# Performance work log

Measured on AMD Instinct MI355X. Metric: run time of the kernel, lower is better.

Reference implementation:

```python
"""Hybrid diffusion / flow-matching backbone layer (parallel head groups, Hymba style).

Inputs:  x (BATCH, SEQ, D_MODEL) noisy latent tokens on a grid of width GRID_W,
         c (BATCH, D_MODEL) timestep + pooled condition vector,
         ctx (BATCH, CTX_LEN, D_MODEL) context tokens (un-noised prefix, no positions),
         c_ctx (D_MODEL,) learned modulation vector for context tokens, plus all weights.
Output:  (BATCH, SEQ, D_MODEL) latent stream after DEPTH layers and a final RMSNorm.

Per layer (same weights for context and latent tokens):
  macaron half-step SwiGLU FFN -> token mixing [GQA head group | bidirectional mLSTM head group]
  -> macaron half-step SwiGLU FFN, every sub-layer pre-RMSNorm + adaLN (shift, scale, gate).
"""
import jax, jax.numpy as jnp
from jax import lax


D_MODEL = 2048
BATCH = 8
SEQ = 2048
DEPTH = 1

GRID_W = 64
CTX_LEN = 256
HEAD_DIM = 128
MIX_WIDTH = D_MODEL
ATT_HEADS = MIX_WIDTH // 2 // HEAD_DIM
KV_HEADS = ATT_HEADS // 4
GROUP = ATT_HEADS // KV_HEADS
M_HEADS = (MIX_WIDTH - ATT_HEADS * HEAD_DIM) // HEAD_DIM
ATT_Q_W = ATT_HEADS * HEAD_DIM
KV_W = KV_HEADS * HEAD_DIM
M_W = M_HEADS * HEAD_DIM
N_GATES = 4 * M_HEADS
PROJ_WIDTH = ATT_Q_W + 2 * KV_W + 4 * M_W + N_GATES
SPLIT_POINTS = (ATT_Q_W, ATT_Q_W + KV_W, ATT_Q_W + 2 * KV_W, ATT_Q_W + 2 * KV_W + 2 * M_W,
                ATT_Q_W + 2 * KV_W + 3 * M_W, ATT_Q_W + 2 * KV_W + 4 * M_W)
AXIS_DIM = HEAD_DIM // 2
ROPE_THETA = 10000.0
Q_BLOCK = 128
MLSTM_CHUNK = 64
CONV_K = 5
D_FF = 256 * ((8 * D_MODEL // 3 + 255) // 256)
N_MOD = 9
RMS_EPS = 1e-6


def rms_norm(x, g):
    xf = x.astype(jnp.float32)
    y = xf * lax.rsqrt(jnp.mean(xf * xf, axis=-1, keepdims=True) + RMS_EPS)
    return (y * g.astype(jnp.float32)).astype(x.dtype)


def adaln(x, g, mod, i):
    return rms_norm(x, g) * (1 + mod[:, i + 1, None, :]) + mod[:, i, None, :]


def half_step_ffn(x, mod, i, g, w_up, w_down):
    h = adaln(x, g, mod, i)
    a, b = jnp.split(h @ w_up, 2, axis=-1)
    return x + 0.5 * mod[:, i + 2, None, :] * ((jax.nn.silu(a) * b) @ w_down)


def axial_rope_tables(rows):
    row = jnp.repeat(jnp.arange(rows), GRID_W).astype(jnp.float32)
    col = jnp.tile(jnp.arange(GRID_W), rows).astype(jnp.float32)
    inv = jnp.power(ROPE_THETA, -jnp.arange(0, AXIS_DIM, 2, dtype=jnp.float32) / AXIS_DIM)
    ang_r = row[:, None] * inv[None, :]
    ang_c = col[:, None] * inv[None, :]
    return (jnp.cos(ang_r), jnp.sin(ang_r), jnp.cos(ang_c), jnp.sin(ang_c))


def rotate_half(x, cos, sin):
    x1, x2 = jnp.split(x, 2, axis=-1)
    c, s = cos[:, None, :], sin[:, None, :]
    return jnp.concatenate([x1 * c - x2 * s, x2 * c + x1 * s], axis=-1)


def apply_axial_rope(x, rope):
    cr, sr, cc, sc = rope
    xr, xcol = jnp.split(x.astype(jnp.float32), 2, axis=-1)
    return jnp.concatenate([rotate_half(xr, cr, sr), rotate_half(xcol, cc, sc)], axis=-1).astype(x.dtype)


def short_conv(x, w, b):
    y = lax.conv_general_dilated(x, w[:, None, :].astype(x.dtype), window_strides=(1,),
                                 padding=[(CONV_K // 2, CONV_K // 2)],
                                 dimension_numbers=('NWC', 'WIO', 'NWC'),
                                 feature_group_count=x.shape[-1])
    return y + b


def mixer_projections(h, w_in, q_gain, k_gain, conv_w, conv_b, gate_b, rope):
    B, T, _ = h.shape
    aq, ak, av, mqk, mv, mo, gt = jnp.split(h @ w_in, SPLIT_POINTS, axis=-1)
    aq = rms_norm(aq.reshape(B, T, ATT_HEADS, HEAD_DIM), q_gain)
    ak = rms_norm(ak.reshape(B, T, KV_HEADS, HEAD_DIM), k_gain)
    if rope is not None:
        aq = apply_axial_rope(aq, rope)
        ak = apply_axial_rope(ak, rope)
    av = av.reshape(B, T, KV_HEADS, HEAD_DIM)
    mq, mk = jnp.split(jax.nn.silu(short_conv(mqk, conv_w, conv_b)), 2, axis=-1)
    mq = mq.reshape(B, T, M_HEADS, HEAD_DIM)
    mk = mk.reshape(B, T, M_HEADS, HEAD_DIM) * HEAD_DIM ** -0.5
    mv = mv.reshape(B, T, M_HEADS, HEAD_DIM)
    mo = jax.nn.sigmoid(mo)
    gt = (gt.astype(jnp.float32) + gate_b.astype(jnp.float32)).reshape(B, T, 4, M_HEADS)
    ig_f = gt[:, :, 0]
    lf_f = jax.nn.log_sigmoid(gt[:, :, 1])
    ig_b = gt[:, :, 2]
    lf_b = jax.nn.log_sigmoid(gt[:, :, 3])
    return (aq, ak, av), (mq, mk, mv, mo, ig_f, lf_f, ig_b, lf_b)


def attend(q, k, v):
    s = jnp.einsum('bqhgd,bkhd->bhgqk', q, k, preferred_element_type=jnp.float32) * HEAD_DIM ** -0.5
    p = jax.nn.softmax(s, axis=-1).astype(v.dtype)
    return jnp.einsum('bhgqk,bkhd->bqhgd', p, v)


def latent_attention(q, k_all, v_all):
    B, T = q.shape[:2]
    qb = q.reshape(B, T // Q_BLOCK, Q_BLOCK, KV_HEADS, GROUP, HEAD_DIM).swapaxes(0, 1)
    out = lax.map(lambda blk: attend(blk, k_all, v_all), qb)
    return out.swapaxes(0, 1).reshape(B, T, ATT_Q_W)


def mlstm_chunk(carry, inp):
    C0, n0, m0 = carry
    q, k, v, ig, lf = inp
    L = q.shape[2]
    b = jnp.cumsum(lf, axis=-1)
    lower = jnp.tril(jnp.ones((L, L), dtype=bool))
    d_log = jnp.where(lower, b[..., :, None] - b[..., None, :] + ig[..., None, :], -jnp.inf)
    inter = b + m0[..., None]
    m = jnp.maximum(inter, jnp.max(d_log, axis=-1))
    s = jnp.einsum('bhld,bhsd->bhls', q, k) * jnp.exp(d_log - m[..., None])
    a = jnp.exp(inter - m)
    num = jnp.einsum('bhls,bhsd->bhld', s, v) + a[..., None] * jnp.einsum('bhld,bhde->bhle', q, C0)
    den = jnp.abs(jnp.sum(s, axis=-1) + a * jnp.einsum('bhld,bhd->bhl', q, n0))
    h = num / jnp.maximum(den, jnp.exp(-m))[..., None]
    g = b[..., -1:] - b + ig
    total = b[..., -1] + m0
    m_new = jnp.maximum(total, jnp.max(g, axis=-1))
    wg = jnp.exp(g - m_new[..., None])
    decay = jnp.exp(total - m_new)
    C_new = decay[..., None, None] * C0 + jnp.einsum('bhs,bhsd,bhse->bhde', wg, k, v)
    n_new = decay[..., None] * n0 + jnp.einsum('bhs,bhsd->bhd', wg, k)
    return (C_new, n_new, m_new), h


def mlstm_scan(q, k, v, ig, lf, state):
    B, T, H, d = q.shape
    nc = T // MLSTM_CHUNK

    def chunks(a):
        a = a.astype(jnp.float32).reshape((B, nc, MLSTM_CHUNK) + a.shape[2:])
        return jnp.moveaxis(jnp.moveaxis(a, 3, 2), 1, 0)

    state, h = lax.scan(mlstm_chunk, state, (chunks(q), chunks(k), chunks(v), chunks(ig), chunks(lf)))
    h = jnp.moveaxis(jnp.moveaxis(h, 0, 1), 2, 3).reshape(B, T, H, d)
    return h, state


def mlstm_bidir(q, k, v, ig_f, lf_f, ig_b, lf_b, s_f, s_b):
    h_f, s_f = mlstm_scan(q, k, v, ig_f, lf_f, s_f)
    flip = lambda a: jnp.flip(a, axis=1)
    h_b, s_b = mlstm_scan(flip(q), flip(k), flip(v), flip(ig_b), flip(lf_b), s_b)
    return (h_f + flip(h_b)).astype(q.dtype), s_f, s_b


def mixer_output(att, hm, mo, m_gain, w_out):
    B, T = att.shape[:2]
    hm = rms_norm(hm, m_gain.reshape(M_HEADS, HEAD_DIM)) * mo.reshape(B, T, M_HEADS, HEAD_DIM)
    return jnp.concatenate([att.reshape(B, T, ATT_Q_W), hm.reshape(B, T, M_W)], axis=-1) @ w_out


def setup_inputs(seed: int = 0) -> dict:
    key = jax.random.key(seed)
    ks = jax.random.split(key, 20)
    D = D_MODEL
    nrm = lambda k, shape, scale: jax.random.normal(k, shape, jnp.float32) * scale
    f_bias = jnp.linspace(3.0, 6.0, M_HEADS, dtype=jnp.float32)
    gate_sel = jnp.array([0.0, 1.0, 0.0, 1.0], jnp.float32)
    gate_b = (nrm(ks[16], (DEPTH, 4, M_HEADS), 0.1)
              + gate_sel[None, :, None] * f_bias[None, None, :]).reshape(DEPTH, N_GATES)
    return {
        'x': nrm(ks[0], (BATCH, SEQ, D), 1.0),
        'c': nrm(ks[1], (BATCH, D), 1.0),
        'ctx': nrm(ks[2], (BATCH, CTX_LEN, D), 1.0),
        'c_ctx': nrm(ks[3], (D,), 1.0),
        'w_mod': nrm(ks[4], (DEPTH, D, N_MOD * D), 0.5 * D ** -0.5),
        'b_mod': nrm(ks[5], (DEPTH, N_MOD * D), 0.02),
        'g_norm': 1.0 + nrm(ks[6], (DEPTH, 3, D), 0.02),
        'w_ffn1_up': nrm(ks[7], (DEPTH, D, 2 * D_FF), D ** -0.5),
        'w_ffn1_down': nrm(ks[8], (DEPTH, D_FF, D), D_FF ** -0.5),
        'w_ffn2_up': nrm(ks[9], (DEPTH, D, 2 * D_FF), D ** -0.5),
        'w_ffn2_down': nrm(ks[10], (DEPTH, D_FF, D), D_FF ** -0.5),
        'w_in': nrm(ks[11], (DEPTH, D, PROJ_WIDTH), D ** -0.5),
        'q_gain': 1.0 + nrm(ks[12], (DEPTH, HEAD_DIM), 0.02),
        'k_gain': 1.0 + nrm(ks[13], (DEPTH, HEAD_DIM), 0.02),
        'conv_w': nrm(ks[14], (DEPTH, CONV_K, 2 * M_W), CONV_K ** -0.5),
        'conv_b': nrm(ks[15], (DEPTH, 2 * M_W), 0.02),
        'gate_b': gate_b,
        'm_gain': 1.0 + nrm(ks[17], (DEPTH, M_W), 0.02),
        'w_out': nrm(ks[18], (DEPTH, MIX_WIDTH, D), MIX_WIDTH ** -0.5),
        'g_final': 1.0 + nrm(ks[19], (D,), 0.02),
    }


def reference(x, c, ctx, c_ctx, w_mod, b_mod, g_norm, w_ffn1_up, w_ffn1_down, w_ffn2_up, w_ffn2_down,
              w_in, q_gain, k_gain, conv_w, conv_b, gate_b, m_gain, w_out, g_final):
    B, T, _ = x.shape
    ROWS = T // GRID_W
    rope = axial_rope_tables(ROWS)
    silu_c = jax.nn.silu(c)
    silu_cc = jax.nn.silu(c_ctx)[None, :]
    zero_state = (jnp.zeros((B, M_HEADS, HEAD_DIM, HEAD_DIM), jnp.float32),
                  jnp.zeros((B, M_HEADS, HEAD_DIM), jnp.float32),
                  jnp.zeros((B, M_HEADS), jnp.float32))
    xl, xc = x, ctx
    for l in range(DEPTH):
        mod_l = (silu_c @ w_mod[l] + b_mod[l]).reshape(B, N_MOD, D_MODEL)
        mod_c = (silu_cc @ w_mod[l] + b_mod[l]).reshape(1, N_MOD, D_MODEL)
        xl = half_step_ffn(xl, mod_l, 0, g_norm[l, 0], w_ffn1_up[l], w_ffn1_down[l])
        xc = half_step_ffn(xc, mod_c, 0, g_norm[l, 0], w_ffn1_up[l], w_ffn1_down[l])
        hl = adaln(xl, g_norm[l, 1], mod_l, 3)
        hc = adaln(xc, g_norm[l, 1], mod_c, 3)
        mix = (w_in[l], q_gain[l], k_gain[l], conv_w[l], conv_b[l], gate_b[l])
        (aq_l, ak_l, av_l), m_l = mixer_projections(hl, *mix, rope)
        (aq_c, ak_c, av_c), m_c = mixer_projections(hc, *mix, None)
        hm_c, st_f, st_b = mlstm_bidir(*m_c[:3], *m_c[4:], zero_state, zero_state)
        hm_l, _, _ = mlstm_bidir(*m_l[:3], *m_l[4:], st_f, st_b)
        att_l = latent_attention(aq_l, jnp.concatenate([ak_c, ak_l], axis=1),
                                 jnp.concatenate([av_c, av_l], axis=1))
        xl = xl + mod_l[:, 5, None, :] * mixer_output(att_l, hm_l, m_l[3], m_gain[l], w_out[l])
        xl = half_step_ffn(xl, mod_l, 6, g_norm[l, 2], w_ffn2_up[l], w_ffn2_down[l])
        if l + 1 < DEPTH:
            Bc, Tc = aq_c.shape[:2]
            att_c = attend(aq_c.reshape(Bc, Tc, KV_HEADS, GROUP, HEAD_DIM), ak_c, av_c)
            xc = xc + mod_c[:, 5, None, :] * mixer_output(att_c, hm_c, m_c[3], m_gain[l], w_out[l])
            xc = half_step_ffn(xc, mod_c, 6, g_norm[l, 2], w_ffn2_up[l], w_ffn2_down[l])
    return rms_norm(xl, g_final)
```

## Files before the change

kernel.hip:

```cpp
#include <hip/hip_runtime.h>
#include <hip/hip_cooperative_groups.h>
#include <cstdio>
#include <cstdint>
namespace cg = cooperative_groups;

#define LAS __attribute__((address_space(3)))
typedef unsigned short bf16_t;
typedef short bf16x8 __attribute__((ext_vector_type(8)));
typedef short s16x4 __attribute__((ext_vector_type(4)));
typedef float f32x4 __attribute__((ext_vector_type(4)));
typedef float f32x16 __attribute__((ext_vector_type(16)));
typedef unsigned u32x4 __attribute__((ext_vector_type(4)));
typedef unsigned u32x2 __attribute__((ext_vector_type(2)));

#ifndef PHMASK
#define PHMASK 0x1fff
#endif
#define HAS(k) ((PHMASK >> (k)) & 1)
#ifndef DUPMASK
#define DUPMASK 0
#endif
#ifndef MK_MULTI
#define MK_MULTI 0
#endif

constexpr int DM = 2048, NB = 8, TL = 2048, TCX = 256, NLAT = NB * TL, NCTX = NB * TCX, MR = NLAT + NCTX;
constexpr int DFF = 5632, NUP = 2 * DFF, PW = 5664, PWP = 5888, NMOD = 9, MODW = NMOD * DM;
constexpr int SKV = TCX + TL;
constexpr float RMS_EPS = 1e-6f;
constexpr int NPH = 13;

constexpr size_t al256(size_t x) { return (x + 255) / 256 * 256; }
constexpr size_t WS_MOD = 0;
constexpr size_t WS_CTR = WS_MOD + (size_t)9 * MODW * 4;
constexpr size_t WS_BAR = WS_CTR + 256;
constexpr size_t WS_PCNT = al256(WS_BAR + 3456 * 4);
constexpr size_t WS_ROPE = WS_PCNT + (size_t)3 * 64 * 256;
constexpr size_t WS_WUP1 = al256(WS_ROPE + 4096 * 4);
constexpr size_t WS_WDN1 = WS_WUP1 + (size_t)NUP * DM * 2;
constexpr size_t WS_WIN = WS_WDN1 + (size_t)DM * DFF * 2;
constexpr size_t WS_WOUT = WS_WIN + (size_t)PWP * DM * 2;
constexpr size_t WS_WUP2 = WS_WOUT + (size_t)DM * DM * 2;
constexpr size_t WS_WDN2 = WS_WUP2 + (size_t)NUP * DM * 2;
constexpr size_t WS_H = WS_WDN2 + (size_t)DM * DFF * 2;
constexpr size_t WS_HID = WS_H + (size_t)MR * DM * 2;
constexpr size_t WS_Q = WS_HID;
constexpr size_t WS_K = WS_Q + (size_t)NLAT * 1024 * 2;
constexpr size_t WS_V = WS_K + (size_t)NB * SKV * 256 * 2;
constexpr size_t WS_MQK = WS_V + (size_t)NB * SKV * 256 * 2;
constexpr size_t WS_MV = WS_MQK + (size_t)MR * 2048 * 2;
constexpr size_t WS_MO = WS_MV + (size_t)MR * 1024 * 2;
constexpr size_t WS_GT = WS_MO + (size_t)NLAT * 1024 * 2;
constexpr size_t WS_PROJ_END = WS_GT + (size_t)MR * 32 * 4;
constexpr size_t WS_ATT = WS_HID + (size_t)MR * DFF * 2;
constexpr size_t WS_PART = WS_ATT;
constexpr size_t WS_XC = WS_ATT + (size_t)NLAT * 2048 * 2;
constexpr size_t WS_END = WS_XC + (size_t)NCTX * DM * 4;
static_assert(WS_PROJ_END <= WS_ATT, "projection outputs must fit in the hidden buffer");

constexpr int LDS_STAGE = 131072;
constexpr int LDS_RED = LDS_STAGE;
constexpr int LDS_CTL = LDS_STAGE + 8192;
constexpr int LDS_BYTES = LDS_CTL + 64;
constexpr int QS_LD = 136, JS_LD = 72;
constexpr int ML_QS = 0, ML_KS = ML_QS + 64 * QS_LD * 2, ML_KT = ML_KS + 64 * QS_LD * 2, ML_VT = ML_KT + 128 * 64 * 2, ML_PS = ML_VT + 144 * 64 * 2,
              ML_C0 = ML_PS + 64 * JS_LD * 2, ML_SC = ML_C0 + 144 * QS_LD * 2, ML_CW = ML_SC + 5 * 64 * 4, ML_CB = ML_CW + 5 * 256 * 4, ML_END = ML_CB + 256 * 4;
static_assert(ML_END <= LDS_BYTES, "mLSTM LDS");

struct Params {
    const float *x, *c, *ctx, *c_ctx, *w_mod, *b_mod, *g_norm, *w_up1, *w_dn1, *w_up2, *w_dn2, *w_in, *q_gain, *k_gain, *conv_w, *conv_b, *gate_b, *m_gain, *w_out, *g_final;
    float* out; unsigned char* ws; int ph_lo, ph_hi;
};

__device__ __forceinline__ int otid() { int t = threadIdx.x; asm volatile("" : "+v"(t)); return t; }
__device__ __forceinline__ unsigned cvt_pk_bf16(float lo, float hi) { unsigned r; asm volatile("v_cvt_pk_bf16_f32 %0, %1, %2" : "=v"(r) : "v"(lo), "v"(hi)); return r; }
__device__ __forceinline__ float bf2f(unsigned short v) { return __uint_as_float(((unsigned)v) << 16); }
__device__ __forceinline__ float silu_f(float x) { return x * __builtin_amdgcn_rcpf(1.0f + __expf(-x)); }
__device__ __forceinline__ float sigmoid_f(float x) { return __builtin_amdgcn_rcpf(1.0f + __expf(-x)); }
__device__ __forceinline__ float logsigmoid_f(float x) { return fminf(x, 0.f) - __logf(1.0f + __expf(-fabsf(x))); }

namespace pg8 {
constexpr int BM = 256, BK = 64, HALF = 128, HTB = HALF * BK * 2, NXCD = 8, WGM = 8;
__device__ __forceinline__ int lds_byte(int r, int c) { const int st = (r >> 4) * 2 + (c >> 5), rr = r & 15, cc = c & 31, ob = rr * 64 + cc * 2; return st * 1024 + (ob ^ (((ob >> 9) & 1) << 5)); }
__device__ __forceinline__ void stage_rc(int b, int& R, int& C) { const int st = b / 1024, sb = b % 1024, swz = sb ^ (((sb >> 9) & 1) << 5); R = (st >> 1) * 16 + swz / 64; C = (st & 1) * 32 + (swz % 64) / 2; }
__device__ __forceinline__ int perm32(int rho) { const int n = rho >> 4, i = rho & 15; return 8 * (i >> 2) + 4 * n + (i & 3); }
struct Unit { int pm, pn, ks; };
struct Gemm { const bf16_t* A; const bf16_t* Bt; int M, N, K, ld; };
struct StaticOrder {
    int nM, nN, nwg, G, c, pm0, nNr;
    __device__ void init(int M, int N, int G_, int c_, int pm0_ = 0, int ksplit = 1) { nM = M / BM; nNr = N / BM; nN = nNr * ksplit; nwg = nM * nN; G = G_; c = c_; pm0 = pm0_; }
    __device__ bool next(int i, Unit& u) const {
        const long L = (long)i * G + c; if (L >= nwg) return false;
        int wgid = (int)L; { const int q = nwg / NXCD, r = nwg % NXCD, xcd = wgid % NXCD, off = wgid / NXCD; wgid = (xcd < r ? xcd * (q + 1) : r * (q + 1) + (xcd - r) * q) + off; }
        const int nig = WGM * nN, gid = wgid / nig, fm = gid * WGM, gsz = (nM - fm) < WGM ? (nM - fm) : WGM;
        u.pm = pm0 + fm + ((wgid % nig) % gsz); const int pe = (wgid % nig) / gsz; u.pn = pe % nNr; u.ks = pe / nNr; return true;
    }
};

template <class Epi>
__device__ __forceinline__ void gemm_phase(LAS unsigned char* lds, const Gemm g, const StaticOrder& S, const Epi& E) {
    const int tid = otid(), wid = __builtin_amdgcn_readfirstlane(tid >> 6), lane = tid & 63, wr = wid >> 2, wc = wid & 3, fr = lane & 15, fq = lane >> 4;
    const int K = g.K, nt = K / BK;
    unsigned voffA[2], voffB[2];
#pragma unroll
    for (int i = 0; i < 2; ++i) { int R, C; stage_rc(tid * 16 + i * 8192, R, C); const int Rb = Epi::PERM ? ((R & ~31) + perm32(R & 31)) : R;
        voffA[i] = (unsigned)(R * g.ld + C) * 2u; voffB[i] = (unsigned)(Rb * g.ld + C) * 2u; }
    const size_t kstep = (size_t)(BK * 2);
    const size_t hstep = (size_t)HALF * g.ld * 2;
    const size_t ksB = (size_t)K * 2;
    const size_t tstep = 2 * hstep;
    const unsigned ldsw = (unsigned)wid * 1024u;
    const int aoff = lds_byte(wr * 64 + fr, fq * 8), boff = lds_byte(wc * 32 + fr, fq * 8);
#define PG8_SA(b, h) (((b) * 2 + (h)) * HTB)
#define PG8_SB(b, h) ((4 + (b) * 2 + (h)) * HTB)
#define PG8_STAGE(bufoff, gbase, voff) do { _Pragma("unroll") for (int _i = 0; _i < 2; ++_i) \
        __builtin_amdgcn_global_load_lds((const unsigned*)((const char*)(gbase) + (voff)[_i]), (LAS unsigned*)(lds + (bufoff) + ldsw + _i * 8192), 16, 0, 0); } while (0)
#define PG8_LDA(dst, b, h) do { _Pragma("unroll") for (int m = 0; m < 4; ++m) _Pragma("unroll") for (int k = 0; k < 2; ++k) dst[m][k] = *(const LAS bf16x8*)(lds + PG8_SA(b, h) + aoff + m * 2048 + k * 1024); } while (0)
#define PG8_LDB(dst, b, h) do { _Pragma("unroll") for (int n = 0; n < 2; ++n) _Pragma("unroll") for (int k = 0; k < 2; ++k) dst[n][k] = *(const LAS bf16x8*)(lds + PG8_SB(b, h) + boff + n * 2048 + k * 1024); } while (0)
#define PG8_MMA(ai, bj, At, Bt) do { __builtin_amdgcn_s_setprio(1); _Pragma("unroll") for (int m = 0; m < 4; ++m) _Pragma("unroll") for (int n = 0; n < 2; ++n) _Pragma("unroll") for (int k = 0; k < 2; ++k) \
        acc[ai][bj][m][n] = __builtin_amdgcn_mfma_f32_16x16x32_bf16(Bt[n][k], At[m][k], acc[ai][bj][m][n], 0, 0, 0); __builtin_amdgcn_s_setprio(0); } while (0)
#define PG8_WAIT_V(n) asm volatile("s_waitcnt vmcnt(" #n ")" ::: "memory")
#define PG8_WAIT_L(n) asm volatile("s_waitcnt lgkmcnt(" #n ")" ::: "memory")
#define PG8_BAR __builtin_amdgcn_s_barrier()
#define PG8_SCHED __builtin_amdgcn_sched_barrier(0)
    Unit cur, nxt; int ui = 0;
    if (!S.next(0, cur)) return;
    f32x4 acc[2][2][4][2];
#pragma unroll
    for (int a = 0; a < 2; ++a)
#pragma unroll
        for (int b = 0; b < 2; ++b)
#pragma unroll
            for (int m = 0; m < 4; ++m)
#pragma unroll
                for (int n = 0; n < 2; ++n) acc[a][b][m][n] = (f32x4){0.f, 0.f, 0.f, 0.f};
    bf16x8 At[4][2], B0[2][2], B1[2][2];
    const char* cA = (const char*)g.A + (size_t)cur.pm * tstep + cur.ks * ksB; const char* cB = (const char*)g.Bt + (size_t)cur.pn * tstep + cur.ks * ksB;
    PG8_STAGE(PG8_SB(0, 0), cB, voffB); PG8_STAGE(PG8_SA(0, 0), cA, voffA); PG8_STAGE(PG8_SB(0, 1), cB + hstep, voffB); PG8_STAGE(PG8_SA(0, 1), cA + hstep, voffA);
    if (wr == 1) PG8_BAR;
    PG8_WAIT_V(4); PG8_BAR;
    PG8_STAGE(PG8_SB(1, 0), cB + kstep, voffB); PG8_STAGE(PG8_SA(1, 0), cA + kstep, voffA); PG8_STAGE(PG8_SB(1, 1), cB + hstep + kstep, voffB);
    PG8_WAIT_V(6); PG8_BAR;
    for (;;) {
        const bool has_next = S.next(ui + 1, nxt);
        const char* nA = has_next ? (const char*)g.A + (size_t)nxt.pm * tstep + nxt.ks * ksB : cA; const char* nB = has_next ? (const char*)g.Bt + (size_t)nxt.pn * tstep + nxt.ks * ksB : cB;
        for (int t = 0; t < nt; t += 2) {
            const bool last = (t == nt - 2);
            const char* a1 = cA + (size_t)(t + 1) * kstep;
            const char* a2 = last ? nA : cA + (size_t)(t + 2) * kstep; const char* b2 = last ? nB : cB + (size_t)(t + 2) * kstep;
            const char* a3 = a2 + kstep; const char* b3 = b2 + kstep;
            PG8_LDB(B0, 0, 0); PG8_SCHED; PG8_LDA(At, 0, 0); PG8_STAGE(PG8_SA(1, 1), a1 + hstep, voffA);
            PG8_WAIT_L(8); PG8_BAR; PG8_WAIT_L(0); PG8_MMA(0, 0, At, B0); PG8_BAR; PG8_SCHED;
            PG8_LDB(B1, 0, 1); PG8_STAGE(PG8_SB(0, 0), b2, voffB);
            PG8_BAR; PG8_WAIT_L(0); PG8_MMA(0, 1, At, B1); PG8_BAR;
            PG8_LDA(At, 0, 1); PG8_STAGE(PG8_SA(0, 0), a2, voffA);
            PG8_BAR; PG8_WAIT_L(0); PG8_MMA(1, 0, At, B0); PG8_BAR; PG8_SCHED;
            PG8_STAGE(PG8_SB(0, 1), b2 + hstep, voffB);
            PG8_WAIT_V(6); PG8_BAR; PG8_MMA(1, 1, At, B1); PG8_BAR;
            PG8_LDB(B0, 1, 0); PG8_SCHED; PG8_LDA(At, 1, 0); PG8_STAGE(PG8_SA(0, 1), a2 + hstep, voffA);
            PG8_WAIT_L(8); PG8_BAR; PG8_WAIT_L(0); PG8_MMA(0, 0, At, B0); PG8_BAR; PG8_SCHED;
            PG8_LDB(B1, 1, 1); PG8_STAGE(PG8_SB(1, 0), b3, voffB);
            PG8_BAR; PG8_WAIT_L(0); PG8_MMA(0, 1, At, B1); PG8_BAR;
            PG8_LDA(At, 1, 1); PG8_STAGE(PG8_SA(1, 0), a3, voffA);
            PG8_BAR; PG8_WAIT_L(0); PG8_MMA(1, 0, At, B0); PG8_BAR; PG8_SCHED;
            PG8_STAGE(PG8_SB(1, 1), b3 + hstep, voffB);
            PG8_WAIT_V(6); PG8_BAR; PG8_MMA(1, 1, At, B1); PG8_BAR;
        }
        E(acc, cur, wr, wc, fr, fq);
        if (!has_next) break;
#pragma unroll
        for (int a = 0; a < 2; ++a)
#pragma unroll
            for (int b = 0; b < 2; ++b)
#pragma unroll
                for (int m = 0; m < 4; ++m)
#pragma unroll
                    for (int n = 0; n < 2; ++n) acc[a][b][m][n] = (f32x4){0.f, 0.f, 0.f, 0.f};
        cur = nxt; cA = nA; cB = nB; ++ui;
    }
    PG8_WAIT_V(0);
    if (wr == 0) PG8_BAR;
    PG8_BAR;
#undef PG8_SA
#undef PG8_SB
#undef PG8_STAGE
#undef PG8_LDA
#undef PG8_LDB
#undef PG8_MMA
#undef PG8_WAIT_V
#undef PG8_WAIT_L
// ... 395 lines not shown
__device__ __forceinline__ int jsw(int r, int c) { return r * 64 + ((((c) >> 3) ^ ((r ^ (r >> 3)) & 7)) << 3) + (c & 7); }
__device__ __forceinline__ f32x4 mfma16(bf16x8 a, bf16x8 b, f32x4 c) { return __builtin_amdgcn_mfma_f32_16x16x32_bf16(a, b, c, 0, 0, 0); }
__device__ __forceinline__ void mlstm_stream(const Params& p, LAS unsigned char* lds, int sid) {
    const int tid = otid(), w = __builtin_amdgcn_readfirstlane(tid >> 6), lane = tid & 63, fr = lane & 15, fq = lane >> 4;
    const int dir = sid & 1, h = (sid >> 1) & 7, b = sid >> 4;
    LAS bf16_t* Qs = (LAS bf16_t*)(lds + ML_QS); LAS bf16_t* Ks = (LAS bf16_t*)(lds + ML_KS); LAS bf16_t* KT = (LAS bf16_t*)(lds + ML_KT);
    LAS bf16_t* VT = (LAS bf16_t*)(lds + ML_VT); LAS bf16_t* Ps = (LAS bf16_t*)(lds + ML_PS); LAS bf16_t* C0 = (LAS bf16_t*)(lds + ML_C0);
    LAS float* sc_u = (LAS float*)(lds + ML_SC); LAS float* sc_pm = sc_u + 64; LAS float* sc_a = sc_u + 128; LAS float* sc_e = sc_u + 192;
    LAS float* cw = (LAS float*)(lds + ML_CW); LAS float* cbv = (LAS float*)(lds + ML_CB);
    const bf16_t* MQK = (const bf16_t*)(p.ws + WS_MQK); const bf16_t* MV = (const bf16_t*)(p.ws + WS_MV); const float* GT = (const float*)(p.ws + WS_GT);
    bf16_t* HO = (bf16_t*)(p.ws + WS_H) + (size_t)dir * NLAT * 1024;
    const int cg8 = (tid & 15) * 8, rg = tid >> 4, tl0 = 2 * rg;
    const int i0 = dir ? 63 - tl0 : tl0, i1 = dir ? i0 - 1 : i0 + 1, ie = dir ? i1 : i0;
    __syncthreads();
    for (int i = tid; i < 16 * 64; i += 512) VT[128 * 64 + i] = 0x3F80;
    for (int i = tid; i < 5 * 256; i += 512) { const int j = i >> 8, c = i & 255; cw[i] = p.conv_w[j * 2048 + (c < 128 ? h * 128 + c : 1024 + h * 128 + (c - 128))]; }
    for (int i = tid; i < 256; i += 512) cbv[i] = p.conv_b[i < 128 ? h * 128 + i : 1024 + h * 128 + (i - 128)];
    f32x4 C[9];
#pragma unroll
    for (int i = 0; i < 9; ++i) C[i] = (f32x4){0.f, 0.f, 0.f, 0.f};
    float m0 = 0.f;
    bf16x8 xq[6], xk[6], xv0, xv1; float g_ig, g_lf;
#define ML_CHUNK(ci_, lat_, chunk_, TS_, rbase_, t0_) const bool lat_ = (ci_) >= 4; const int chunk_ = lat_ ? (dir ? 35 - (ci_) : (ci_) - 4) : (dir ? 3 - (ci_) : (ci_)); \
        const int TS_ = lat_ ? TL : TCX; const size_t rbase_ = lat_ ? (size_t)b * TL : (size_t)NLAT + (size_t)b * TCX; const int t0_ = chunk_ * 64;
#define ML_LOAD(ci_) do { ML_CHUNK(ci_, l_, c_, ts_, rb_, t_) \
        { const int tl = dir ? 63 - lane : lane; const size_t row = rb_ + t_ + tl; g_ig = GT[row * 32 + dir * 16 + h]; g_lf = GT[row * 32 + dir * 16 + 8 + h]; } \
        _Pragma("unroll") for (int rr = 0; rr < 6; ++rr) { const int sl = t_ + tl0 - 2 + rr; xq[rr] = (bf16x8){0, 0, 0, 0, 0, 0, 0, 0}; xk[rr] = xq[rr]; \
            if (sl >= 0 && sl < ts_) { const bf16_t* src = MQK + (rb_ + sl) * 2048 + h * 128 + cg8; xq[rr] = *(const bf16x8*)src; xk[rr] = *(const bf16x8*)(src + 1024); } } \
        xv0 = *(const bf16x8*)(MV + (rb_ + t_ + tl0) * 1024 + h * 128 + cg8); xv1 = *(const bf16x8*)(MV + (rb_ + t_ + tl0 + 1) * 1024 + h * 128 + cg8); } while (0)
    ML_LOAD(0);
    __syncthreads();
    for (int ci = 0; ci < 36; ++ci) {
        ML_CHUNK(ci, lat, chunk, TS, rbase, t0)
        (void)TS;
        float wgt, decay, m0n;
        {
            float bc = g_lf;
#pragma unroll
            for (int d = 1; d < 64; d <<= 1) { const float v = __shfl_up(bc, d); if (lane >= d) bc += v; }
            const float uu = g_ig - bc; float px = uu;
#pragma unroll
            for (int d = 1; d < 64; d <<= 1) { const float v = __shfl_up(px, d); if (lane >= d) px = fmaxf(px, v); }
            const float pm = fmaxf(m0, px);
            const float bL = __shfl(bc, 63), pmL = __shfl(pm, 63);
            wgt = __expf(uu - pmL); decay = __expf(m0 - pmL); m0n = bL + pmL;
            if (w == 0) { sc_u[lane] = uu; sc_pm[lane] = pm; sc_a[lane] = __expf(m0 - pm); sc_e[lane] = __expf(-bc - pm); }
        }
        {
            const float w0 = __shfl(wgt, i0), w1 = __shfl(wgt, i1);
#pragma unroll
            for (int qk = 0; qk < 2; ++qk) {
                float y0[8], y1[8];
#pragma unroll
                for (int e = 0; e < 8; ++e) { y0[e] = cbv[qk * 128 + cg8 + e]; y1[e] = y0[e]; }
#pragma unroll
                for (int j = 0; j < 5; ++j) {
                    const f32x4 wa = *(const LAS f32x4*)(cw + j * 256 + qk * 128 + cg8), wb = *(const LAS f32x4*)(cw + j * 256 + qk * 128 + cg8 + 4);
#pragma unroll
                    for (int e = 0; e < 8; ++e) { const float wv = e < 4 ? wa[e] : wb[e - 4]; const bf16x8 xa = qk ? xk[j] : xq[j], xb = qk ? xk[j + 1] : xq[j + 1];
                        y0[e] += wv * bf2f((unsigned short)xa[e]); y1[e] += wv * bf2f((unsigned short)xb[e]); }
                }
                const float ksc = qk ? 0.08838834764831845f : 1.0f;
#pragma unroll
                for (int e = 0; e < 8; ++e) { y0[e] = silu_f(y0[e]) * ksc; y1[e] = silu_f(y1[e]) * ksc; }
                LAS bf16_t* dst = qk ? Ks : Qs;
                u32x4 p0, p1; p0.x = cvt_pk_bf16(y0[0], y0[1]); p0.y = cvt_pk_bf16(y0[2], y0[3]); p0.z = cvt_pk_bf16(y0[4], y0[5]); p0.w = cvt_pk_bf16(y0[6], y0[7]);
                p1.x = cvt_pk_bf16(y1[0], y1[1]); p1.y = cvt_pk_bf16(y1[2], y1[3]); p1.z = cvt_pk_bf16(y1[4], y1[5]); p1.w = cvt_pk_bf16(y1[6], y1[7]);
                *(LAS u32x4*)(dst + i0 * QS_LD + cg8) = p0; *(LAS u32x4*)(dst + i1 * QS_LD + cg8) = p1;
                if (qk) {
#pragma unroll
                    for (int e = 0; e < 8; ++e) { const float a0 = y0[e] * w0, a1 = y1[e] * w1; *(LAS unsigned*)(KT + jsw(cg8 + e, ie)) = dir ? cvt_pk_bf16(a1, a0) : cvt_pk_bf16(a0, a1); }
                }
            }
#pragma unroll
            for (int e = 0; e < 8; ++e) { const unsigned lo = (unsigned short)(dir ? xv1[e] : xv0[e]), hi = (unsigned short)(dir ? xv0[e] : xv1[e]); *(LAS unsigned*)(VT + jsw(cg8 + e, ie)) = lo | (hi << 16); }
        }
        if (ci + 1 < 36) ML_LOAD(ci + 1);
        __syncthreads();
        if (lat) {
            const int it = w >> 1;
#pragma unroll
            for (int jj = 0; jj < 2; ++jj) {
                const int jt = (w & 1) * 2 + jj;
                f32x4 s = (f32x4){0.f, 0.f, 0.f, 0.f};
                if (jt <= it) {
#pragma unroll
                    for (int ks = 0; ks < 4; ++ks) { const bf16x8 a = *(const LAS bf16x8*)(Ks + (jt * 16 + fr) * QS_LD + ks * 32 + fq * 8), bb = *(const LAS bf16x8*)(Qs + (it * 16 + fr) * QS_LD + ks * 32 + fq * 8); s = mfma16(a, bb, s); }
                    const int i = it * 16 + fr, j0 = jt * 16 + 4 * fq; const float pmi = sc_pm[i]; const f32x4 uj = *(const LAS f32x4*)(sc_u + j0);
#pragma unroll
                    for (int r = 0; r < 4; ++r) s[r] = (j0 + r <= i) ? s[r] * __expf(uj[r] - pmi) : 0.f;
                }
                u32x2 pw; pw.x = cvt_pk_bf16(s[0], s[1]); pw.y = cvt_pk_bf16(s[2], s[3]);
                *(LAS u32x2*)(Ps + (it * 16 + fr) * JS_LD + jt * 16 + 4 * fq) = pw;
            }
#pragma unroll
            for (int nt = 0; nt < 9; ++nt) { u32x2 cwd; cwd.x = cvt_pk_bf16(C[nt][0], C[nt][1]); cwd.y = cvt_pk_bf16(C[nt][2], C[nt][3]); *(LAS u32x2*)(C0 + (nt * 16 + fr) * QS_LD + w * 16 + 4 * fq) = cwd; }
        }
        {
            const bf16x8 a0 = *(const LAS bf16x8*)(KT + jsw(w * 16 + fr, fq * 8)), a1 = *(const LAS bf16x8*)(KT + jsw(w * 16 + fr, 32 + fq * 8));
#pragma unroll
            for (int nt = 0; nt < 9; ++nt) { C[nt] *= decay;
                C[nt] = mfma16(a0, *(const LAS bf16x8*)(VT + jsw(nt * 16 + fr, fq * 8)), C[nt]); C[nt] = mfma16(a1, *(const LAS bf16x8*)(VT + jsw(nt * 16 + fr, 32 + fq * 8)), C[nt]); }
        }
        __syncthreads();
        if (lat) {
            const int it = w >> 1, dvh = w & 1, i = it * 16 + fr;
            f32x4 ac[5];
#pragma unroll
            for (int t = 0; t < 5; ++t) ac[t] = (f32x4){0.f, 0.f, 0.f, 0.f};
#pragma unroll
            for (int ks = 0; ks < 4; ++ks) { const bf16x8 bq = *(const LAS bf16x8*)(Qs + i * QS_LD + ks * 32 + fq * 8);
#pragma unroll
                for (int t = 0; t < 5; ++t) { const int row = (t < 4 ? (dvh * 4 + t) * 16 : 128) + fr; ac[t] = mfma16(*(const LAS bf16x8*)(C0 + row * QS_LD + ks * 32 + fq * 8), bq, ac[t]); } }
            const float ai = sc_a[i];
#pragma unroll
            for (int t = 0; t < 5; ++t) ac[t] *= ai;
#pragma unroll
            for (int ks = 0; ks < 2; ++ks) { const bf16x8 bp = *(const LAS bf16x8*)(Ps + i * JS_LD + ks * 32 + fq * 8);
#pragma unroll
                for (int t = 0; t < 5; ++t) { const int row = (t < 4 ? (dvh * 4 + t) * 16 : 128) + fr; ac[t] = mfma16(*(const LAS bf16x8*)(VT + jsw(row, ks * 32 + fq * 8)), bp, ac[t]); } }
            const float den = fmaxf(fabsf(ac[4][0]), sc_e[i]); const float rd = 1.0f / den;
            const size_t row = rbase + t0 + (dir ? 63 - i : i);
#pragma unroll
            for (int t = 0; t < 4; ++t) { u32x2 hw; hw.x = cvt_pk_bf16(ac[t][0] * rd, ac[t][1] * rd); hw.y = cvt_pk_bf16(ac[t][2] * rd, ac[t][3] * rd);
                *(u32x2*)(HO + row * 1024 + h * 128 + (dvh * 4 + t) * 16 + 4 * fq) = hw; }
        }
        m0 = m0n;
        __syncthreads();
    }
#undef ML_LOAD
#undef ML_CHUNK
}

__device__ __forceinline__ void phase_combine(const Params& p) {
    const bf16_t* HF = (const bf16_t*)(p.ws + WS_H); const bf16_t* HB = HF + (size_t)NLAT * 1024; const bf16_t* MO = (const bf16_t*)(p.ws + WS_MO);
    bf16_t* AT = (bf16_t*)(p.ws + WS_ATT);
    const int tid = otid(), c8 = (tid & 127) * 8, rq = tid >> 7;
    f32x4 g0 = *(const f32x4*)(p.m_gain + c8), g1 = *(const f32x4*)(p.m_gain + c8 + 4);
    for (int r = blockIdx.x * 4 + rq; r < NLAT; r += gridDim.x * 4) {
        const bf16x8 a = *(const bf16x8*)(HF + (size_t)r * 1024 + c8), bb = *(const bf16x8*)(HB + (size_t)r * 1024 + c8), mo = *(const bf16x8*)(MO + (size_t)r * 1024 + c8);
        float x[8], ss = 0.f;
#pragma unroll
        for (int e = 0; e < 8; ++e) { x[e] = bf2f((unsigned short)a[e]) + bf2f((unsigned short)bb[e]); ss += x[e] * x[e]; }
        ss += __shfl_xor(ss, 1); ss += __shfl_xor(ss, 2); ss += __shfl_xor(ss, 4); ss += __shfl_xor(ss, 8);
        const float rs = rsqrtf(ss * (1.0f / 128.0f) + RMS_EPS);
        float y[8];
#pragma unroll
        for (int e = 0; e < 8; ++e) y[e] = x[e] * rs * (e < 4 ? g0[e] : g1[e - 4]) * bf2f((unsigned short)mo[e]);
        u32x4 wv; wv.x = cvt_pk_bf16(y[0], y[1]); wv.y = cvt_pk_bf16(y[2], y[3]); wv.z = cvt_pk_bf16(y[4], y[5]); wv.w = cvt_pk_bf16(y[6], y[7]);
        *(u32x4*)(AT + (size_t)r * 2048 + 1024 + c8) = wv;
    }
}

#define XB_TMO      128
#define XB_XCNT(j)  (256  + 64 * (j))
#define XB_XSUB(j)  (1280 + 64 * (j))
#define XB_XGEN(j)  (2304 + 64 * (j))
#define XB_TOP      3328
#define XB_TOPGEN   3392
#define XCD_BAR_WORDS 3456
#define XB_SPIN_CAP (1u << 22)
__device__ __forceinline__ unsigned xb_ld(unsigned* p)              { return __hip_atomic_load(p, __ATOMIC_RELAXED, __HIP_MEMORY_SCOPE_AGENT); }
__device__ __forceinline__ unsigned xb_add(unsigned* p, unsigned v) { return __hip_atomic_fetch_add(p, v, __ATOMIC_RELAXED, __HIP_MEMORY_SCOPE_AGENT); }
__device__ __forceinline__ unsigned xb_xcc_id() { return (unsigned)__builtin_amdgcn_s_getreg((3 << 11) | 20) & 0xFu; }
#define XB_SPIN(cond, bar) do { unsigned _sp = 0; while (cond) { __builtin_amdgcn_s_sleep(1); \
    if ((++_sp & 255u) == 0u) { if (xb_ld(&(bar)[XB_TMO])) break; if (_sp > XB_SPIN_CAP) { atomicAdd(&(bar)[XB_TMO], 1u); break; } } } } while (0)
struct XcdBarrier { unsigned* bar; unsigned x; volatile LAS unsigned* st; };
__device__ __forceinline__ XcdBarrier xcd_barrier_post(unsigned* bar, volatile LAS unsigned* st) {
    XcdBarrier b; b.bar = bar; b.x = xb_xcc_id(); b.st = st;
    if (threadIdx.x == 0) (void)xb_add(&bar[XB_XCNT(b.x)], 1u);
    return b;
}
__device__ __forceinline__ void xcd_barrier_complete(unsigned* bar, unsigned x, unsigned& nloc, unsigned& nx) {
    const unsigned G = gridDim.x * gridDim.y * gridDim.z;
    unsigned sum, cnt, mine, sp = 0u;
    for (;;) {
        sum = 0u; cnt = 0u; mine = 0u;
#pragma unroll
        for (unsigned j = 0; j < 16; ++j) { const unsigned c = xb_ld(&bar[XB_XCNT(j)]); sum += c; cnt += (c > 0u) ? 1u : 0u; mine = (j == x) ? c : mine; }
        if (sum == G) break;
        __builtin_amdgcn_s_sleep(1);
        if ((++sp & 255u) == 0u) { if (xb_ld(&bar[XB_TMO])) break; if (sp > XB_SPIN_CAP) { atomicAdd(&bar[XB_TMO], 1u); break; } }
    }
    nloc = mine > 0u ? mine : 1u; nx = cnt > 0u ? cnt : 1u;
}
__device__ __forceinline__ void xcd_barrier(const XcdBarrier& b) {
    asm volatile("s_waitcnt vmcnt(0)" ::: "memory");
    __syncthreads();
    if (threadIdx.x == 0) {
        unsigned* bar = b.bar;
        __builtin_amdgcn_s_waitcnt(0);
        unsigned nloc = b.st[0], nx = b.st[1];
        if (nloc == 0u) { xcd_barrier_complete(bar, b.x, nloc, nx); b.st[0] = nloc; b.st[1] = nx; }
        const unsigned old = xb_add(&bar[XB_XSUB(b.x)], 1u);
        const unsigned gen = old / nloc;
        if (old + 1u == (gen + 1u) * nloc) {
            __builtin_amdgcn_fence(__ATOMIC_RELEASE, "agent");
            asm volatile("s_waitcnt vmcnt(0)" ::: "memory");
            const unsigned og = xb_add(&bar[XB_TOP], 1u);
            const unsigned tg = og / nx;
            if (og + 1u == (tg + 1u) * nx) xb_add(&bar[XB_TOPGEN], 1u);
            else XB_SPIN(xb_ld(&bar[XB_TOPGEN]) == tg, bar);
            __builtin_amdgcn_fence(__ATOMIC_ACQUIRE, "agent");
            xb_add(&bar[XB_XGEN(b.x)], 1u);
            asm volatile("s_waitcnt vmcnt(0)" ::: "memory");
        } else {
            XB_SPIN(xb_ld(&bar[XB_XGEN(b.x)]) == gen, bar);
            __builtin_amdgcn_fence(__ATOMIC_ACQUIRE, "agent");
            asm volatile("s_waitcnt vmcnt(0)" ::: "memory");
        }
    }
    __syncthreads();
}

__device__ __forceinline__ void panel_handoff(unsigned* cnt, unsigned need) {
    asm volatile("s_waitcnt vmcnt(0)" ::: "memory"); __syncthreads();
    if (threadIdx.x == 0) {
        __builtin_amdgcn_fence(__ATOMIC_RELEASE, "agent"); asm volatile("s_waitcnt vmcnt(0)" ::: "memory");
        (void)__hip_atomic_fetch_add(cnt, 1u, __ATOMIC_RELAXED, __HIP_MEMORY_SCOPE_AGENT);
        unsigned sp = 0u; while (__hip_atomic_load(cnt, __ATOMIC_RELAXED, __HIP_MEMORY_SCOPE_AGENT) < need) { __builtin_amdgcn_s_sleep(1); if (++sp > (1u << 22)) break; }
        __builtin_amdgcn_fence(__ATOMIC_ACQUIRE, "agent"); asm volatile("s_waitcnt vmcnt(0)" ::: "memory");
    }
    __syncthreads();
}

__global__ void __launch_bounds__(512, 2) fwd_megakernel(Params p0) {
    extern __shared__ __attribute__((aligned(16))) unsigned char lds_raw[];
    LAS unsigned char* lds = (LAS unsigned char*)lds_raw;
    if (threadIdx.x < 16) ((LAS unsigned*)(lds + LDS_CTL))[threadIdx.x] = 0u;
    __syncthreads();
    XcdBarrier xbar; xbar.bar = (unsigned*)(p0.ws + WS_BAR); xbar.x = 0; xbar.st = (volatile LAS unsigned*)(lds + LDS_CTL + 16);
    if (p0.ph_hi - p0.ph_lo > 1) xbar = xcd_barrier_post((unsigned*)(p0.ws + WS_BAR), (volatile LAS unsigned*)(lds + LDS_CTL + 16));
    for (int ph = p0.ph_lo; ph < p0.ph_hi; ++ph) {
#if defined(__HIP_DEVICE_COMPILE__)
        const __attribute__((address_space(4))) Params* pp = (const __attribute__((address_space(4))) Params*)__builtin_amdgcn_kernarg_segment_ptr();
        asm volatile("" : "+s"(pp));
        const Params p = *pp;
        int G = gridDim.x, bid = blockIdx.x; asm volatile("" : "+s"(G), "+s"(bid));
#else
        const Params p = p0; int G = 0, bid = 0;
#endif
        unsigned char* ws = p.ws;
        float* mod = (float*)(ws + WS_MOD);
        const bool fuse = (G == 256) && (p0.ph_hi - p0.ph_lo > 1);
        if (fuse && (ph == 9 || ph == 12)) continue;
        for (int rep = 0; rep < (((DUPMASK >> ph) & 1) ? 2 : 1); ++rep)
        if (HAS(0) && ph == 0) {
            phase_prep(p, lds, rep == 0);
        } else if (HAS(1) && (ph == 1 || ph == 4 || ph == 9)) {
            const float* sl = ph == 1 ? p.x : p.out; const float* scx = p.ctx;
            const int nrows = ph == 9 ? NLAT : MR, midx = ph == 1 ? 0 : (ph == 4 ? 3 : 6);
            if (fuse && ph == 4)
                phase_rows<0>(sl, scx, MR, p.g_norm + DM, mod, 3, (bf16_t*)(ws + WS_H), nullptr, (const float*)(ws + WS_PART), NLAT + bid * 8, G * 8);
            else
            phase_rows<0>(sl, scx, nrows, p.g_norm + (ph == 1 ? 0 : (ph == 4 ? 1 : 2)) * DM, mod, midx, (bf16_t*)(ws + WS_H), nullptr, ph == 4 ? (const float*)(ws + WS_PART) : nullptr);
        } else if (HAS(2) && (ph == 2 || ph == 10)) {
            pg8::Gemm g{(const bf16_t*)(ws + WS_H), (const bf16_t*)(ws + (ph == 2 ? WS_WUP1 : WS_WUP2)), ph == 2 ? MR : NLAT, NUP, DM, DM};
            pg8::StaticOrder S; S.init(g.M, g.N, G, bid);
            EpiSwiglu E{(bf16_t*)(ws + WS_HID)};
            pg8::gemm_phase<EpiSwiglu>(lds, g, S, E);
            if (ph == 2) { const int busy = S.nwg % G; if (busy != 0 && bid >= busy) prep_weights(p, lds, 1, bid - busy, G - busy); else if (busy == 0) prep_weights(p, lds, 1, bid, G); }
        } else if (HAS(3) && (ph == 3 || ph == 8 || ph == 11)) {
            pg8::Gemm g;
            if (ph == 3) g = pg8::Gemm{(const bf16_t*)(ws + WS_HID), (const bf16_t*)(ws + WS_WDN1), NLAT, DM, DFF, DFF};
            else if (ph == 8) g = pg8::Gemm{(const bf16_t*)(ws + WS_ATT), (const bf16_t*)(ws + WS_WOUT), NLAT, DM, DM, DM};
            else g = pg8::Gemm{(const bf16_t*)(ws + WS_HID), (const bf16_t*)(ws + WS_WDN2), NLAT, DM, DFF, DFF};
            pg8::StaticOrder S; S.init(g.M, g.N, G, bid);
            EpiResid E{ph == 3 ? p.x : p.out, p.ctx, p.out, nullptr, mod, ph == 3 ? 2 : (ph == 8 ? 5 : 8), ph == 8 ? 1.0f : 0.5f};
            pg8::gemm_phase<EpiResid>(lds, g, S, E);
            if (fuse) {
                pg8::Unit u0; S.next(0, u0);
                unsigned* cnt = (unsigned*)(ws + WS_PCNT) + ((ph == 3 ? 0 : (ph == 8 ? 1 : 2)) * 64 + u0.pm) * 64;
                panel_handoff(cnt, 4u);
                const int r0 = u0.pm * 256 + (u0.pn & 3) * 64;
                if (ph == 11) phase_rows<1>(p.out, nullptr, r0 + 64, p.g_final, nullptr, 0, nullptr, p.out, nullptr, r0, 8);
                else phase_rows<0>(p.out, nullptr, r0 + 64, p.g_norm + (ph == 3 ? 1 : 2) * DM, mod, ph == 3 ? 3 : 6, (bf16_t*)(ws + WS_H), nullptr, nullptr, r0, 8);
            }
            if (ph == 3) {
                pg8::Gemm g2{(const bf16_t*)(ws + WS_HID), (const bf16_t*)(ws + WS_WDN1), NCTX, DM, DFF / 4, DFF};
                pg8::StaticOrder S2; S2.init(NCTX, DM, G, bid, 64, 4);
                EpiPartial E2{(float*)(ws + WS_PART)};
                pg8::gemm_phase<EpiPartial>(lds, g2, S2, E2);
            }
        } else if (HAS(5) && ph == 5) {
            pg8::Gemm g{(const bf16_t*)(ws + WS_H), (const bf16_t*)(ws + WS_WIN), MR, PWP, DM, DM};
            pg8::StaticOrder S; S.init(g.M, g.N, G, bid);
            EpiWin E{(bf16_t*)(ws + WS_Q), (bf16_t*)(ws + WS_K), (bf16_t*)(ws + WS_V), (bf16_t*)(ws + WS_MQK), (bf16_t*)(ws + WS_MV), (bf16_t*)(ws + WS_MO), (float*)(ws + WS_GT),
                     p.q_gain, p.k_gain, p.gate_b, (const float*)(ws + WS_ROPE), (LAS float*)(lds + LDS_RED)};
            pg8::gemm_phase<EpiWin>(lds, g, S, E);
            { const int busy = S.nwg % G; if (busy != 0 && bid >= busy) prep_weights(p, lds, 2, bid - busy, G - busy); else if (busy == 0) prep_weights(p, lds, 2, bid, G); }
        } else if (HAS(6) && ph == 6) {
#if !defined(NO_MLSTM)
            for (int s = bid; s < 128 && rep == 0; s += G) mlstm_stream(p, lds, s);
#endif
#if !defined(NO_ATTN)
            {
                int* ctr = (int*)(ws + WS_CTR) + rep * 8;
                for (int qi = 0; qi < 8; ++qi) {
                    const int bq = (bid + qi) & 7;
                    for (;;) {
                        __syncthreads();
                        if (otid() == 0) { int v = __hip_atomic_load(ctr + bq, __ATOMIC_RELAXED, __HIP_MEMORY_SCOPE_AGENT); if (v < 64) v = atomicAdd(ctr + bq, 1); *(LAS int*)(lds + LDS_CTL) = v; }
                        __syncthreads();
                        const int u = *(LAS int*)(lds + LDS_CTL);
                        if (u >= 64) break;
                        attn_unit(p, lds_raw, bq * 64 + u);
                    }
                }
            }
#endif
        } else if (HAS(7) && ph == 7) {
            phase_combine(p);
        } else if (HAS(12) && ph == 12) {
            phase_rows<1>(p.out, nullptr, NLAT, p.g_final, nullptr, 0, nullptr, p.out, nullptr);
        }
        if (ph + 1 < p0.ph_hi && !(fuse && ph == 11)) {
            if (p0.ph_hi > 1000) cg::this_grid().sync(); else xcd_barrier(xbar);
        }
    }
}

extern "C" void kernel_launch(void* const* d_in, const int* in_sizes, int n_in, void* d_out, int out_size, void* d_ws, size_t ws_size, hipStream_t stream) {
    static int grid = 0;
    if (grid == 0) {
        if (n_in != 20 || out_size != NLAT * DM || ws_size < WS_END) { fprintf(stderr, "kernel_launch: unexpected shapes (n_in %d out %d ws %zu need %zu)\n", n_in, out_size, ws_size, (size_t)WS_END); grid = -1; return; }
        int dev = 0, cus = 0, per_cu = 0;
        hipGetDevice(&dev); hipDeviceGetAttribute(&cus, hipDeviceAttributeMultiprocessorCount, dev);
        if (hipFuncSetAttribute((const void*)fwd_megakernel, hipFuncAttributeMaxDynamicSharedMemorySize, LDS_BYTES) != hipSuccess) { fprintf(stderr, "kernel_launch: hipFuncSetAttribute failed\n"); grid = -1; return; }
        hipOccupancyMaxActiveBlocksPerMultiprocessor(&per_cu, (const void*)fwd_megakernel, 512, LDS_BYTES);
        if (per_cu < 1) { fprintf(stderr, "kernel_launch: occupancy query says %d blocks per CU\n", per_cu); per_cu = 1; }
        (void)hipGetLastError();
        grid = cus * 1;
    }
    if (grid < 0) return;
    (void)hipMemsetAsync((char*)d_ws + WS_MOD, 0, (size_t)(WS_ROPE - WS_MOD), stream);
    Params p{};
    p.x = (const float*)d_in[0]; p.c = (const float*)d_in[1]; p.ctx = (const float*)d_in[2]; p.c_ctx = (const float*)d_in[3]; p.w_mod = (const float*)d_in[4]; p.b_mod = (const float*)d_in[5];
    p.g_norm = (const float*)d_in[6]; p.w_up1 = (const float*)d_in[7]; p.w_dn1 = (const float*)d_in[8]; p.w_up2 = (const float*)d_in[9]; p.w_dn2 = (const float*)d_in[10]; p.w_in = (const float*)d_in[11];
    p.q_gain = (const float*)d_in[12]; p.k_gain = (const float*)d_in[13]; p.conv_w = (const float*)d_in[14]; p.conv_b = (const float*)d_in[15]; p.gate_b = (const float*)d_in[16]; p.m_gain = (const float*)d_in[17];
    p.w_out = (const float*)d_in[18]; p.g_final = (const float*)d_in[19]; p.out = (float*)d_out; p.ws = (unsigned char*)d_ws;
#if MK_MULTI
    for (int ph = 0; ph < NPH; ++ph) { p.ph_lo = ph; p.ph_hi = ph + 1; hipLaunchKernelGGL(fwd_megakernel, dim3(grid), dim3(512), LDS_BYTES, stream, p); }
#else
    p.ph_lo = 0; p.ph_hi = NPH;
    void* args[] = {&p};
    hipError_t e = hipLaunchCooperativeKernel((const void*)fwd_megakernel, dim3(grid), dim3(512), args, LDS_BYTES, stream);
    if (e != hipSuccess) fprintf(stderr, "cooperative launch failed: %s (grid %d)\n", hipGetErrorString(e), grid);
#endif
}
```

Baseline: 3.399 ms.

## Fuse mLSTM combine into mixing phase via per-stream completion counters

Removes the separate combine phase (and its grid barrier) in fused mode. Each mLSTM stream now publishes completion through an atomic counter, and after attention work blocks claim combine items dynamically, spin-waiting until both directional streams for that (batch, head) are done. This overlaps the RMSNorm/gating combine with the tail of attention and drops one global sync. The cost is spin-waiting, extra atomics and a larger counter workspace. Correctness depends on the counters being reset between calls.

```diff
diff --git a/kernel.hip b/kernel.hip
--- a/kernel.hip
+++ b/kernel.hip
@@ -35,7 +35,7 @@
 constexpr size_t WS_CTR = WS_MOD + (size_t)9 * MODW * 4;
 constexpr size_t WS_BAR = WS_CTR + 256;
 constexpr size_t WS_PCNT = al256(WS_BAR + 3456 * 4);
-constexpr size_t WS_ROPE = WS_PCNT + (size_t)3 * 64 * 256;
+constexpr size_t WS_ROPE = WS_PCNT + (size_t)(4 * 64 + 1) * 256;
 constexpr size_t WS_WUP1 = al256(WS_ROPE + 4096 * 4);
 constexpr size_t WS_WDN1 = WS_WUP1 + (size_t)NUP * DM * 2;
 constexpr size_t WS_WIN = WS_WDN1 + (size_t)DM * DFF * 2;
@@ -737,6 +737,33 @@
     }
 }
 
+__device__ __forceinline__ void combine_item(const Params& p, int b, int h, int t0) {
+    const bf16_t* HF = (const bf16_t*)(p.ws + WS_H); const bf16_t* HB = HF + (size_t)NLAT * 1024; const bf16_t* MO = (const bf16_t*)(p.ws + WS_MO);
+    bf16_t* AT = (bf16_t*)(p.ws + WS_ATT);
+    const int tid = otid(), c8 = (tid & 15) * 8, tr = tid >> 4;
+    const f32x4 g0 = *(const f32x4*)(p.m_gain + h * 128 + c8), g1 = *(const f32x4*)(p.m_gain + h * 128 + c8 + 4);
+    for (int it = 0; it < 16; it += 4) {
+        bf16x8 a[4], bb[4], mo[4];
+#pragma unroll
+        for (int q = 0; q < 4; ++q) { const size_t r = (size_t)b * TL + t0 + (it + q) * 32 + tr; const size_t o = r * 1024 + h * 128 + c8;
+            a[q] = *(const bf16x8*)(HF + o); bb[q] = *(const bf16x8*)(HB + o); mo[q] = *(const bf16x8*)(MO + o); }
+#pragma unroll
+        for (int q = 0; q < 4; ++q) {
+            float x[8], ss = 0.f;
+#pragma unroll
+            for (int e = 0; e < 8; ++e) { x[e] = bf2f((unsigned short)a[q][e]) + bf2f((unsigned short)bb[q][e]); ss += x[e] * x[e]; }
+            ss += __shfl_xor(ss, 1); ss += __shfl_xor(ss, 2); ss += __shfl_xor(ss, 4); ss += __shfl_xor(ss, 8);
+            const float rs = rsqrtf(ss * (1.0f / 128.0f) + RMS_EPS);
+            float y[8];
+#pragma unroll
+            for (int e = 0; e < 8; ++e) y[e] = x[e] * rs * (e < 4 ? g0[e] : g1[e - 4]) * bf2f((unsigned short)mo[q][e]);
+            u32x4 wv; wv.x = cvt_pk_bf16(y[0], y[1]); wv.y = cvt_pk_bf16(y[2], y[3]); wv.z = cvt_pk_bf16(y[4], y[5]); wv.w = cvt_pk_bf16(y[6], y[7]);
+            const size_t r = (size_t)b * TL + t0 + (it + q) * 32 + tr;
+            *(u32x4*)(AT + r * 2048 + 1024 + h * 128 + c8) = wv;
+        }
+    }
+}
+
 #define XB_TMO      128
 #define XB_XCNT(j)  (256  + 64 * (j))
 #define XB_XSUB(j)  (1280 + 64 * (j))
@@ -828,7 +855,7 @@
         unsigned char* ws = p.ws;
         float* mod = (float*)(ws + WS_MOD);
         const bool fuse = (G == 256) && (p0.ph_hi - p0.ph_lo > 1);
-        if (fuse && (ph == 9 || ph == 12)) continue;
+        if (fuse && (ph == 7 || ph == 9 || ph == 12)) continue;
         for (int rep = 0; rep < (((DUPMASK >> ph) & 1) ? 2 : 1); ++rep)
         if (HAS(0) && ph == 0) {
             phase_prep(p, lds, rep == 0);
@@ -876,7 +903,11 @@
             { const int busy = S.nwg % G; if (busy != 0 && bid >= busy) prep_weights(p, lds, 2, bid - busy, G - busy); else if (busy == 0) prep_weights(p, lds, 2, bid, G); }
         } else if (HAS(6) && ph == 6) {
 #if !defined(NO_MLSTM)
-            for (int s = bid; s < 128 && rep == 0; s += G) mlstm_stream(p, lds, s);
+            for (int s = bid; s < 128 && rep == 0; s += G) { mlstm_stream(p, lds, s);
+                if (fuse) {
+                    asm volatile("s_waitcnt vmcnt(0)" ::: "memory"); __syncthreads();
+                    if (otid() == 0) { __builtin_amdgcn_fence(__ATOMIC_RELEASE, "agent"); asm volatile("s_waitcnt vmcnt(0)" ::: "memory");
+                        (void)__hip_atomic_fetch_add((unsigned*)(ws + WS_PCNT) + (3 * 64 + (s >> 1)) * 64, 1u, __ATOMIC_RELAXED, __HIP_MEMORY_SCOPE_AGENT); } } }
 #endif
 #if !defined(NO_ATTN)
             {
@@ -894,6 +925,21 @@
                 }
             }
 #endif
+            if (fuse) {
+                unsigned* pc = (unsigned*)(ws + WS_PCNT);
+                for (;;) {
+                    __syncthreads();
+                    if (otid() == 0) { unsigned v = __hip_atomic_fetch_add(pc + 4 * 64 * 64, 1u, __ATOMIC_RELAXED, __HIP_MEMORY_SCOPE_AGENT);
+                        if (v < 256u) { unsigned* c2 = pc + (3 * 64 + (v >> 2)) * 64; unsigned sp = 0u;
+                            while (__hip_atomic_load(c2, __ATOMIC_RELAXED, __HIP_MEMORY_SCOPE_AGENT) < 2u) { __builtin_amdgcn_s_sleep(1); if (++sp > (1u << 22)) break; }
+                            __builtin_amdgcn_fence(__ATOMIC_ACQUIRE, "agent"); asm volatile("s_waitcnt vmcnt(0)" ::: "memory"); }
+                        *(LAS int*)(lds + LDS_CTL) = (int)v; }
+                    __syncthreads();
+                    const int v = *(LAS int*)(lds + LDS_CTL);
+                    if (v >= 256) break;
+                    combine_item(p, v >> 5, (v >> 2) & 7, (v & 3) * 512);
+                }
+            }
         } else if (HAS(7) && ph == 7) {
             phase_combine(p);
         } else if (HAS(12) && ph == 12) {
```

Result: no change. 3.390 ms (-0.3%).
